# Performance work log

Hardware: AMD Instinct MI355X
Metric: run time of the kernel (lower is better)

Reference implementation:

```python
import jax
import jax.numpy as jnp
from jax import lax
import numpy as np

D_MODEL = 1024
BATCH = 16
SEQ = 2048
DEPTH = 2

HEAD_DIM = 64
LRU_WIDTH = D_MODEL // 2
LRU_BLOCKS = 8
LRU_BLOCK_DIM = LRU_WIDTH // LRU_BLOCKS
CONV_WIDTH = 4
LRU_C = 8.0
NSA_HEADS = D_MODEL // 128
NSA_KV_HEADS = 2
NSA_GROUP = NSA_HEADS // NSA_KV_HEADS
NSA_WIDTH = NSA_HEADS * HEAD_DIM
NSA_KV_WIDTH = NSA_KV_HEADS * HEAD_DIM
CMP_LEN = 32
CMP_STRIDE = 16
SLC_LEN = 64
N_SELECT = 16
WINDOW = 512
SLC_Q_CHUNK = 32
FOX_HEADS = D_MODEL // 128
FOX_WIDTH = FOX_HEADS * HEAD_DIM
Q_BLOCK = 128
D_MIX = LRU_WIDTH + NSA_WIDTH + FOX_WIDTH
IN_SPLITS = (LRU_WIDTH, LRU_WIDTH,
             NSA_WIDTH, NSA_KV_WIDTH, NSA_KV_WIDTH, NSA_KV_WIDTH, NSA_KV_WIDTH, NSA_KV_WIDTH, NSA_KV_WIDTH,
             3 * NSA_HEADS, NSA_WIDTH,
             FOX_WIDTH, FOX_WIDTH, FOX_WIDTH, FOX_HEADS, FOX_WIDTH)
D_IN = sum(IN_SPLITS)
IN_OFFSETS = tuple(int(o) for o in np.cumsum(IN_SPLITS)[:-1])
NORM_EPS = 1e-6
NEG_INF = -1e30
FORCE_SCORE = 1e9
ATTN_SCALE = HEAD_DIM ** -0.5


def rmsnorm(x, g):
    x32 = x.astype(jnp.float32)
    y = x32 * lax.rsqrt(jnp.mean(x32 * x32, axis=-1, keepdims=True) + NORM_EPS)
    return (y * g.astype(jnp.float32)).astype(x.dtype)


def split_heads(t, n_heads):
    return t.reshape(t.shape[0], t.shape[1], n_heads, HEAD_DIM)


def safe_softmax(s, mask):
    s = jnp.where(mask, s.astype(jnp.float32), NEG_INF)
    m = jnp.max(s, axis=-1, keepdims=True)
    e = jnp.where(mask, jnp.exp(s - m), 0.0)
    return e / jnp.maximum(jnp.sum(e, axis=-1, keepdims=True), 1e-30)


def linear_combine(c1, c2):
    a1, b1 = c1
    a2, b2 = c2
    return a1 * a2, a2 * b1 + b2


def rglru_group(u, z, conv_w, conv_b, wa, ba, wx, bx, lam):
    bsz, seq, width = u.shape
    u_pad = jnp.pad(u, ((0, 0), (CONV_WIDTH - 1, 0), (0, 0)))
    xc = conv_b + sum(u_pad[:, k:k + seq] * conv_w[k] for k in range(CONV_WIDTH))
    xh = xc.reshape(bsz, seq, LRU_BLOCKS, LRU_BLOCK_DIM)
    r = jax.nn.sigmoid(jnp.einsum('bshi,hij->bshj', xh, wa).reshape(bsz, seq, width) + ba)
    i = jax.nn.sigmoid(jnp.einsum('bshi,hij->bshj', xh, wx).reshape(bsz, seq, width) + bx)
    log_a = -LRU_C * r.astype(jnp.float32) * jax.nn.softplus(-lam.astype(jnp.float32))
    a = jnp.exp(log_a)
    b = jnp.sqrt(-jnp.expm1(2.0 * log_a)) * (i * xc).astype(jnp.float32)
    _, h = lax.associative_scan(linear_combine, (a, b), axis=1)
    return h.astype(u.dtype) * jax.nn.silu(z)


def nsa_compressed(q, kc, vc, pe_k, pe_v, wck, wcv, k_g):
    bsz, seq = kc.shape[0], kc.shape[1]
    n_cmp = (seq - CMP_LEN) // CMP_STRIDE + 1
    n_slc = seq // SLC_LEN
    starts = jnp.arange(n_cmp) * CMP_STRIDE
    tok = starts[:, None] + jnp.arange(CMP_LEN)[None, :]
    k_cmp = jnp.einsum('bnlgd,lde->bnge', kc[:, tok] + pe_k[:, None, :], wck)
    v_cmp = jnp.einsum('bnlgd,lde->bnge', vc[:, tok] + pe_v[:, None, :], wcv)
    k_cmp = rmsnorm(k_cmp, k_g)
    qg = q.reshape(bsz, seq, NSA_KV_HEADS, NSA_GROUP, HEAD_DIM)
    s = jnp.einsum('bsgrd,bngd->bgrsn', qg, k_cmp) * ATTN_SCALE
    t = jnp.arange(seq)
    mask = (starts + CMP_LEN - 1)[None, :] <= t[:, None]
    p = safe_softmax(s, mask)
    o = jnp.einsum('bgrsn,bngd->bsgrd', p, v_cmp).reshape(bsz, seq, NSA_HEADS, HEAD_DIM)
    slc_starts = jnp.arange(n_slc) * SLC_LEN
    overlap = ((starts[:, None] <= slc_starts[None, :] + SLC_LEN - 1)
               & (starts[:, None] + CMP_LEN - 1 >= slc_starts[None, :])).astype(jnp.float32)
    importance = jnp.einsum('bgrsn,nj->bgsj', p, overlap)
    return o.astype(q.dtype), importance


def nsa_selected(q, ks, vs, importance):
    bsz, seq = ks.shape[0], ks.shape[1]
    n_slc = seq // SLC_LEN
    k_sel = min(N_SELECT, n_slc)
    t = jnp.arange(seq)
    blk_t = t // SLC_LEN
    j = jnp.arange(n_slc)
    valid = j[None, :] <= blk_t[:, None]
    forced = (j[None, :] == 0) | (j[None, :] == blk_t[:, None]) | (j[None, :] == blk_t[:, None] - 1)
    score = jnp.where(valid, jnp.where(forced, FORCE_SCORE, importance), NEG_INF)
    vals, idx = lax.top_k(score, k_sel)
    sel_ok = vals > 0.5 * NEG_INF
    ks_blk = ks.reshape(bsz, n_slc, SLC_LEN, NSA_KV_HEADS, HEAD_DIM).transpose(0, 3, 1, 2, 4)
    vs_blk = vs.reshape(bsz, n_slc, SLC_LEN, NSA_KV_HEADS, HEAD_DIM).transpose(0, 3, 1, 2, 4)
    n_chunk = seq // SLC_Q_CHUNK
    q_c = q.reshape(bsz, n_chunk, SLC_Q_CHUNK, NSA_KV_HEADS, NSA_GROUP, HEAD_DIM).transpose(1, 0, 2, 3, 4, 5)
    idx_c = idx.reshape(bsz, NSA_KV_HEADS, n_chunk, SLC_Q_CHUNK, k_sel).transpose(2, 0, 1, 3, 4)
    ok_c = sel_ok.reshape(bsz, NSA_KV_HEADS, n_chunk, SLC_Q_CHUNK, k_sel).transpose(2, 0, 1, 3, 4)
    t_c = t.reshape(n_chunk, SLC_Q_CHUNK)
    bi = jnp.arange(bsz)[:, None, None, None]
    gi = jnp.arange(NSA_KV_HEADS)[None, :, None, None]

    def chunk(args):
        qb, ib, okb, tb = args
        kk = ks_blk[bi, gi, ib]
        vv = vs_blk[bi, gi, ib]
        s = jnp.einsum('bcgrd,bgcknd->bgrckn', qb, kk) * ATTN_SCALE
        pos = ib[..., None] * SLC_LEN + jnp.arange(SLC_LEN)
        mask = okb[..., None] & (pos <= tb[None, None, :, None, None])
        s = s.reshape(bsz, NSA_KV_HEADS, NSA_GROUP, SLC_Q_CHUNK, k_sel * SLC_LEN)
        mask = mask.reshape(bsz, NSA_KV_HEADS, 1, SLC_Q_CHUNK, k_sel * SLC_LEN)
        p = safe_softmax(s, mask)
        vv = vv.reshape(bsz, NSA_KV_HEADS, SLC_Q_CHUNK, k_sel * SLC_LEN, HEAD_DIM)
        return jnp.einsum('bgrcm,bgcmd->bcgrd', p, vv).astype(q.dtype)

    o = lax.map(chunk, (q_c, idx_c, ok_c, t_c))
    return o.transpose(1, 0, 2, 3, 4, 5).reshape(bsz, seq, NSA_HEADS, HEAD_DIM)


def nsa_window(q, kw, vw):
    bsz, seq = kw.shape[0], kw.shape[1]
    n_blk = seq // Q_BLOCK
    span = Q_BLOCK + WINDOW
    k_pad = jnp.pad(kw, ((0, 0), (WINDOW, 0), (0, 0), (0, 0)))
    v_pad = jnp.pad(vw, ((0, 0), (WINDOW, 0), (0, 0), (0, 0)))
    q_b = q.reshape(bsz, n_blk, Q_BLOCK, NSA_KV_HEADS, NSA_GROUP, HEAD_DIM).transpose(1, 0, 2, 3, 4, 5)

    def blk(args):
        b_idx, qb = args
        start = b_idx * Q_BLOCK
        kb = lax.dynamic_slice_in_dim(k_pad, start, span, axis=1)
        vb = lax.dynamic_slice_in_dim(v_pad, start, span, axis=1)
        t = start + jnp.arange(Q_BLOCK)
        s_pos = start - WINDOW + jnp.arange(span)
        diff = t[:, None] - s_pos[None, :]
        mask = (s_pos[None, :] >= 0) & (diff >= 0) & (diff < WINDOW)
        s = jnp.einsum('bqgrd,bkgd->bgrqk', qb, kb) * ATTN_SCALE
        p = safe_softmax(s, mask)
        return jnp.einsum('bgrqk,bkgd->bqgrd', p, vb).astype(q.dtype)

    o = lax.map(blk, (jnp.arange(n_blk), q_b))
    return o.transpose(1, 0, 2, 3, 4, 5).reshape(bsz, seq, NSA_HEADS, HEAD_DIM)


def nsa_group(q, kc, vc, ks, vs, kw, vw, gate_logits, z, q_g, k_g, pe_k, pe_v, wck, wcv, gate_b):
    bsz, seq = q.shape[0], q.shape[1]
    q = rmsnorm(split_heads(q, NSA_HEADS), q_g)
    kc, vc, ks, vs, kw, vw = (split_heads(t, NSA_KV_HEADS) for t in (kc, vc, ks, vs, kw, vw))
    o_cmp, importance = nsa_compressed(q, kc, vc, pe_k, pe_v, wck, wcv, k_g[0])
    o_slc = nsa_selected(q, rmsnorm(ks, k_g[1]), vs, importance)
    o_win = nsa_window(q, rmsnorm(kw, k_g[2]), vw)
    g = jax.nn.sigmoid(gate_logits + gate_b).reshape(bsz, seq, NSA_HEADS, 3)
    o = g[..., 0:1] * o_cmp + g[..., 1:2] * o_slc + g[..., 2:3] * o_win
    return o.reshape(bsz, seq, NSA_WIDTH).astype(z.dtype) * jax.nn.silu(z)


def fox_group(q, k, v, f_logits, z, q_g, k_g, f_b):
    bsz, seq = q.shape[0], q.shape[1]
    q = rmsnorm(split_heads(q, FOX_HEADS), q_g)
    k = rmsnorm(split_heads(k, FOX_HEADS), k_g)
    v = split_heads(v, FOX_HEADS)
    log_f = jax.nn.log_sigmoid(f_logits.astype(jnp.float32) + f_b.astype(jnp.float32))
    c = jnp.cumsum(log_f, axis=1).transpose(0, 2, 1)
    n_blk = seq // Q_BLOCK
    q_b = q.reshape(bsz, n_blk, Q_BLOCK, FOX_HEADS, HEAD_DIM).transpose(1, 0, 2, 3, 4)
    c_b = c.reshape(bsz, FOX_HEADS, n_blk, Q_BLOCK).transpose(2, 0, 1, 3)
    s_pos = jnp.arange(seq)

    def blk(args):
        b_idx, qb, cb = args
        t = b_idx * Q_BLOCK + jnp.arange(Q_BLOCK)
        s = (jnp.einsum('bqhd,bshd->bhqs', qb, k).astype(jnp.float32) * ATTN_SCALE
             + cb[..., None] - c[:, :, None, :])
        mask = s_pos[None, :] <= t[:, None]
        p = safe_softmax(s, mask)
        return jnp.einsum('bhqs,bshd->bqhd', p, v).astype(q.dtype)

    o = lax.map(blk, (jnp.arange(n_blk), q_b, c_b))
    o = o.transpose(1, 0, 2, 3, 4).reshape(bsz, seq, FOX_WIDTH)
    return o.astype(z.dtype) * jax.nn.silu(z)


def hybrid_layer(x, norm_g, w_in, w_out, conv_w, conv_b, lru_wa, lru_ba, lru_wx, lru_bx, lru_lambda,
                 nsa_q_g, nsa_k_g, cmp_pe_k, cmp_pe_v, cmp_wk, cmp_wv, nsa_gate_b,
                 fox_q_g, fox_k_g, fox_f_b):
    h = rmsnorm(x, norm_g)
    proj = jnp.einsum('bsd,de->bse', h, w_in)
    (lru_u, lru_z, nsa_q, nsa_kc, nsa_vc, nsa_ks, nsa_vs, nsa_kw, nsa_vw, nsa_gl, nsa_z,
     fox_q, fox_k, fox_v, fox_fl, fox_z) = jnp.split(proj, IN_OFFSETS, axis=-1)
    y_lru = rglru_group(lru_u, lru_z, conv_w, conv_b, lru_wa, lru_ba, lru_wx, lru_bx, lru_lambda)
    y_nsa = nsa_group(nsa_q, nsa_kc, nsa_vc, nsa_ks, nsa_vs, nsa_kw, nsa_vw, nsa_gl, nsa_z,
                      nsa_q_g, nsa_k_g, cmp_pe_k, cmp_pe_v, cmp_wk, cmp_wv, nsa_gate_b)
    y_fox = fox_group(fox_q, fox_k, fox_v, fox_fl, fox_z, fox_q_g, fox_k_g, fox_f_b)
    y = jnp.concatenate([y_lru, y_nsa, y_fox], axis=-1)
    return x + jnp.einsum('bse,ed->bsd', y, w_out)


def setup_inputs(seed: int = 0) -> dict:
    key = jax.random.key(seed)
    ks = jax.random.split(key, 22)
    f32 = jnp.float32
# ... rest of the reference not shown
```

## Files before the change

### kernel.hip

```cpp
#define DUP 0
#include <hip/hip_runtime.h>
#include <hip/hip_cooperative_groups.h>
#include <stdint.h>
#include <stdio.h>
namespace cg = cooperative_groups;

#define DI __device__ __forceinline__
typedef unsigned short bf16_t;
typedef short bf16x8 __attribute__((ext_vector_type(8)));
typedef float f32x4 __attribute__((ext_vector_type(4)));
typedef float f32x16 __attribute__((ext_vector_type(16)));
typedef unsigned u32x4 __attribute__((ext_vector_type(4)));
typedef unsigned u32x2 __attribute__((ext_vector_type(2)));

constexpr int NB = 16, SEQ = 2048, DM = 1024, NT = NB * SEQ;
constexpr int DIN = 4896, DMIX = 1536, PP = 4864, NPAD = 5120;
constexpr int C_U = 0, C_Z = 512, C_NQ = 1024, C_KC = 1536, C_VC = 1664, C_KS = 1792, C_VS = 1920, C_KW = 2048, C_VW = 2176,
              C_NZ = 2304, C_FQ = 2816, C_FK = 3328, C_FV = 3840, C_FZ = 4352;
constexpr float LOG2E = 1.4426950408889634f, QS = 0.125f * LOG2E, EPS = 1e-6f;

constexpr size_t WS_P = 0;
constexpr size_t WS_HY = WS_P + (size_t)NT * PP * 2;
constexpr size_t WS_H = WS_HY + (size_t)NT * DMIX * 2;
constexpr size_t WS_SS = WS_H + (size_t)NT * DM * 2;
constexpr size_t WS_GL = WS_SS + (size_t)NT * 4;
constexpr size_t WS_WIN = WS_GL + (size_t)NT * 32 * 4;
constexpr size_t WS_WOUT = WS_WIN + (size_t)2 * NPAD * DM * 2;
constexpr size_t WS_WA = WS_WOUT + (size_t)2 * DM * DMIX * 2;
constexpr size_t WS_WX = WS_WA + 131072;
constexpr size_t WS_WCK = WS_WX + 131072;
constexpr size_t WS_WCV = WS_WCK + 524288;
constexpr size_t WS_BKV = WS_WCV + 524288;
constexpr size_t WS_BND = WS_BKV + 1024;
constexpr size_t WS_GAINS = WS_BKV + 2048;
constexpr size_t WS_C2 = WS_BKV + 8192;
constexpr size_t WS_KCMP = WS_C2 + (size_t)NB * 8 * SEQ * 4;
constexpr size_t WS_VCMP = WS_KCMP + 524288;
constexpr size_t WS_CTL = WS_VCMP + 524288;
constexpr size_t WS_CTL_BYTES = 16384;
constexpr size_t WS_END = WS_CTL + WS_CTL_BYTES;

constexpr int LDS_BYTES = 143360;

struct Args { const float* in[21]; float* out; unsigned char* ws; int ph_lo, ph_hi; };
enum { I_X = 0, I_NG, I_WIN, I_WOUT, I_CW, I_CB, I_WA, I_BA, I_WX, I_BX, I_LAM, I_NQG, I_NKG, I_PEK, I_PEV, I_WCK, I_WCV, I_GB, I_FQG, I_FKG, I_FFB };

DI int opaque_tid() { int t = threadIdx.x; asm volatile("" : "+v"(t)); return t; }
DI unsigned f2bf(float f) { unsigned u = __float_as_uint(f); return (u + 0x7fffu + ((u >> 16) & 1u)) >> 16; }
DI float bf2f(unsigned h) { return __uint_as_float(h << 16); }
DI unsigned pk2(float lo, float hi) { return f2bf(lo) | (f2bf(hi) << 16); }
DI float wave_sum(float v) { for (int o = 32; o; o >>= 1) v += __shfl_xor(v, o); return v; }
DI float sigmoidf_(float x) { return 1.f / (1.f + __expf(-x)); }
DI float siluf_(float x) { return x / (1.f + __expf(-x)); }
DI void unpack8(u32x4 r, float* f) {
#pragma unroll
    for (int i = 0; i < 4; ++i) { f[2 * i] = bf2f(r[i] & 0xffffu); f[2 * i + 1] = bf2f(r[i] >> 16); }
}

DI int win_col(int pc) {
    if (pc < 2304) return pc; if (pc < 4352) return pc + 24; if (pc < 4864) return pc + 32;
    if (pc < 4888) return 2304 + pc - 4864; if (pc < 4896) return 4376 + pc - 4888; return -1;
}
DI void wtile(const float* src, int ldsrc, bf16_t* dst, int K, int n0, int k0, int mode, float* t) {
    const int tid = opaque_tid();
#pragma unroll
    for (int i = 0; i < 8; ++i) {
        int kk = (tid >> 6) + 8 * i, nn = tid & 63, n = n0 + nn; int oc = mode ? win_col(n) : n;
        t[kk * 65 + nn] = oc >= 0 ? src[(size_t)(k0 + kk) * ldsrc + oc] : 0.f;
    }
    __syncthreads();
    {   const int nn = tid >> 3, k8 = (tid & 7) * 8; u32x4 w;
#pragma unroll
        for (int i = 0; i < 4; ++i) w[i] = pk2(t[(k8 + 2 * i) * 65 + nn], t[(k8 + 2 * i + 1) * 65 + nn]);
        *(u32x4*)(dst + (size_t)(n0 + nn) * K + k0 + k8) = w; }
    __syncthreads();
}
DI void wtile4(const float* src, int ldsrc, bf16_t* dst, int K, int n0, int k0, int mode, float* t  ) {
    const int tid = opaque_tid();
#pragma unroll
    for (int i = 0; i < 8; ++i)
#pragma unroll
        for (int q = 0; q < 4; ++q) {
            const int kk = (tid >> 6) + 8 * i, nn = (tid & 63) + 64 * q, n = n0 + nn; const int oc = mode ? win_col(n) : n;
            t[kk * 257 + nn] = oc >= 0 ? src[(size_t)(k0 + kk) * ldsrc + oc] : 0.f;
        }
    __syncthreads();
#pragma unroll
    for (int q = 0; q < 4; ++q) { const int nn = (tid >> 3) + 64 * q, k8 = (tid & 7) * 8; u32x4 w;
#pragma unroll
        for (int i = 0; i < 4; ++i) w[i] = pk2(t[(k8 + 2 * i) * 257 + nn], t[(k8 + 2 * i + 1) * 257 + nn]);
        *(u32x4*)(dst + (size_t)(n0 + nn) * K + k0 + k8) = w; }
    __syncthreads();
}
DI void phase_wprep(const Args& a, float* ldsf) {
    unsigned char* ws = a.ws;
    constexpr int PER = 320 + 96 + 8 + 8 + 32 + 32 + 2;
    for (int u = blockIdx.x; u < 2 * PER; u += gridDim.x) {
        int l = u / PER, r = u % PER;
        if (r < 320 && l == 1 && gridDim.x >= 256) continue;
        if (r < 320) { wtile4(a.in[I_WIN] + (size_t)l * DM * DIN, DIN, (bf16_t*)(ws + WS_WIN) + (size_t)l * NPAD * DM, DM, (r % 20) * 256, (r / 20) * 64, 1, ldsf); continue; }
        r -= 320;
        if (r < 96) { wtile4(a.in[I_WOUT] + (size_t)l * DMIX * DM, DM, (bf16_t*)(ws + WS_WOUT) + (size_t)l * DM * DMIX, DMIX, (r % 4) * 256, (r / 4) * 64, 0, ldsf); continue; }
        r -= 96;
        if (r < 8) { wtile(a.in[I_WA] + (size_t)(l * 8 + r) * 4096, 64, (bf16_t*)(ws + WS_WA) + (size_t)(l * 8 + r) * 4096, 64, 0, 0, 0, ldsf); continue; }
        r -= 8;
        if (r < 8) { wtile(a.in[I_WX] + (size_t)(l * 8 + r) * 4096, 64, (bf16_t*)(ws + WS_WX) + (size_t)(l * 8 + r) * 4096, 64, 0, 0, 0, ldsf); continue; }
        r -= 8;
        if (r < 32) { wtile(a.in[I_WCK] + (size_t)l * 131072, 64, (bf16_t*)(ws + WS_WCK) + (size_t)l * 131072, 2048, 0, r * 64, 0, ldsf); continue; }
        r -= 32;
        if (r < 32) { wtile(a.in[I_WCV] + (size_t)l * 131072, 64, (bf16_t*)(ws + WS_WCV) + (size_t)l * 131072, 2048, 0, r * 64, 0, ldsf); continue; }
        r -= 32;
        {
            const float* pe = a.in[r ? I_PEV : I_PEK] + (size_t)l * 2048; const float* w = a.in[r ? I_WCV : I_WCK] + (size_t)l * 131072;
            const int e = threadIdx.x & 63, part = threadIdx.x >> 6; float s = 0.f;
#pragma unroll 16
            for (int k = part * 256; k < part * 256 + 256; ++k) s += pe[k] * w[(size_t)k * 64 + e];
            ldsf[part * 64 + e] = s; __syncthreads();
            if (threadIdx.x < 64) { float t = 0.f; for (int p = 0; p < 8; ++p) t += ldsf[p * 64 + e]; ((float*)(ws + WS_BKV))[(l * 2 + r) * 64 + e] = t; }
            if (r == 1 && threadIdx.x < 64) { float* gn = (float*)(ws + WS_GAINS) + l * 320;
                gn[e] = a.in[I_NQG][l * 64 + e] * QS; gn[64 + e] = a.in[I_NKG][(l * 3 + 1) * 64 + e]; gn[128 + e] = a.in[I_NKG][(l * 3 + 2) * 64 + e]; gn[192 + e] = a.in[I_FQG][l * 64 + e] * QS; gn[256 + e] = a.in[I_FKG][l * 64 + e]; }
            if (r == 0 && threadIdx.x < 64) {
                float gq = fabsf(a.in[I_NQG][l * 64 + e]), k0 = fabsf(a.in[I_NKG][(l * 3 + 0) * 64 + e]), k1 = fabsf(a.in[I_NKG][(l * 3 + 1) * 64 + e]), k2 = fabsf(a.in[I_NKG][(l * 3 + 2) * 64 + e]);
                float fq = fabsf(a.in[I_FQG][l * 64 + e]), fk = fabsf(a.in[I_FKG][l * 64 + e]);
                for (int o = 32; o; o >>= 1) { gq = fmaxf(gq, __shfl_xor(gq, o)); k0 = fmaxf(k0, __shfl_xor(k0, o)); k1 = fmaxf(k1, __shfl_xor(k1, o)); k2 = fmaxf(k2, __shfl_xor(k2, o)); fq = fmaxf(fq, __shfl_xor(fq, o)); fk = fmaxf(fk, __shfl_xor(fk, o)); }
                if (e == 0) { float* bnd = (float*)(ws + WS_BND) + l * 4; bnd[0] = QS * 64.f * gq * k0 * 1.01f + 0.5f; bnd[1] = QS * 64.f * gq * k1 * 1.01f + 0.5f; bnd[2] = QS * 64.f * gq * k2 * 1.01f + 0.5f; bnd[3] = QS * 64.f * fq * fk * 1.01f + 0.5f; }
            }
            __syncthreads();
        }
    }
}

DI void win1_late(const Args& a, float* ldsf) {
    if (gridDim.x < 256 || blockIdx.x < 128) return;
    for (int r = (int)blockIdx.x - 128; r < 1280; r += (int)gridDim.x - 128)
        wtile(a.in[I_WIN] + (size_t)DM * DIN, DIN, (bf16_t*)(a.ws + WS_WIN) + (size_t)NPAD * DM, DM, (r % 80) * 64, (r / 80) * 64, 1, ldsf);
}

DI void phase_rms(const float* x, const float* g, bf16_t* H) {
    const int tid_ = opaque_tid(); const int lane = tid_ & 63, wid = tid_ >> 6;
    const int stride = gridDim.x * 8;
    int row = blockIdx.x * 8 + wid;
    f32x4 v[4], vn[4];
    if (row < NT) {
#pragma unroll
        for (int i = 0; i < 4; ++i) vn[i] = ((const f32x4*)(x + (size_t)row * DM))[lane + 64 * i];
    }
    for (; row < NT; row += stride) {
#pragma unroll
        for (int i = 0; i < 4; ++i) v[i] = vn[i];
        if (row + stride < NT) {
#pragma unroll
            for (int i = 0; i < 4; ++i) vn[i] = ((const f32x4*)(x + (size_t)(row + stride) * DM))[lane + 64 * i];
        }
        float ss = 0.f;
#pragma unroll
        for (int i = 0; i < 4; ++i) ss += v[i][0] * v[i][0] + v[i][1] * v[i][1] + v[i][2] * v[i][2] + v[i][3] * v[i][3];
        ss = wave_sum(ss);
        const float r = rsqrtf(ss * (1.f / DM) + EPS);
#pragma unroll
        for (int i = 0; i < 4; ++i) {
            const f32x4 gg = ((const f32x4*)g)[lane + 64 * i];
            u32x2 o; o[0] = pk2(v[i][0] * r * gg[0], v[i][1] * r * gg[1]); o[1] = pk2(v[i][2] * r * gg[2], v[i][3] * r * gg[3]);
            *(u32x2*)(H + (size_t)row * DM + (lane + 64 * i) * 4) = o;
        }
    }
}

namespace pg8 {
#define PG8_LAS __attribute__((address_space(3)))
typedef unsigned short bf16_t;
typedef short bf16x8 __attribute__((ext_vector_type(8)));
typedef float f32x4 __attribute__((ext_vector_type(4)));
typedef unsigned u32x4 __attribute__((ext_vector_type(4)));
constexpr int BM = 256, BK = 64, HALF = 128, HTB = HALF * BK * 2  , STAGE_BYTES = 8 * HTB, NXCD = 8, WGM = 8;

__host__ __device__ __forceinline__ int lds_byte(int r, int c) { const int st = (r >> 4) * 2 + (c >> 5), rr = r & 15, cc = c & 31, ob = rr * 64 + cc * 2; return st * 1024 + (ob ^ (((ob >> 9) & 1) << 5)); }
__host__ __device__ __forceinline__ void stage_rc(int b, int& R, int& C) { const int st = b / 1024, sb = b % 1024, swz = sb ^ (((sb >> 9) & 1) << 5); R = (st >> 1) * 16 + swz / 64; C = (st & 1) * 32 + (swz % 64) / 2; }
__host__ __device__ __forceinline__ int perm32(int rho) { const int n = rho >> 4, i = rho & 15; return 8 * (i >> 2) + 4 * n + (i & 3); }

struct Unit { int pm, pn; };
struct Gemm { const bf16_t* A; const bf16_t* Bt; int M, N, K; };

struct StaticOrder {
    int nM, nN, nwg, G, c;
    __host__ __device__ void init(int M, int N, int G_, int c_) { nM = M / BM; nN = N / BM; nwg = nM * nN; G = G_; c = c_; }
    __host__ __device__ bool next(int i, Unit& u) const {
        const long L = (long)i * G + c; if (L >= nwg) return false;
        int wgid = (int)L; { const int q = nwg / NXCD, r = nwg % NXCD, xcd = wgid % NXCD, off = wgid / NXCD; wgid = (xcd < r ? xcd * (q + 1) : r * (q + 1) + (xcd - r) * q) + off; }
        const int nig = WGM * nN, gid = wgid / nig, fm = gid * WGM, gsz = (nM - fm) < WGM ? (nM - fm) : WGM;
        u.pm = fm + ((wgid % nig) % gsz); u.pn = (wgid % nig) / gsz; return true;
    }
    __device__ __forceinline__ void a_ready(const Unit&) const {}
    __device__ __forceinline__ void done(const Unit&) const {}
};
__device__ __forceinline__ unsigned cvt_pk_bf16(float lo, float hi) { unsigned r; asm volatile("v_cvt_pk_bf16_f32 %0, %1, %2" : "=v"(r) : "v"(lo), "v"(hi)); return r; }

struct EpiProjF {
    static constexpr bool PERM = true, AFTER_DRAIN = false;
    bf16_t* P; const float* ss; PG8_LAS float* xs  ; const float* gains  ;
    __device__ __forceinline__ void operator()(const f32x4 (&acc)[2][2][4][2], const Unit& u, int wr, int wc, int fr, int fq) const {
        const int row0 = u.pm * BM + wr * 64 + fr;
        const int col0 = u.pn * BM + wc * 32 + 8 * fq;
        const int pn = u.pn, wid = wr * 4 + wc;
        const bool need = (pn == 4) | (pn == 5) | (pn == 7) | (pn == 8) | ((pn >= 11) & (pn <= 14));
        float hs[2][4][2];
        if (need) {
#pragma unroll
            for (int ai = 0; ai < 2; ++ai)
#pragma unroll
                for (int m = 0; m < 4; ++m)
#pragma unroll
                    for (int bj = 0; bj < 2; ++bj) { const f32x4 v0 = acc[ai][bj][m][0], v1 = acc[ai][bj][m][1];
                        float s = v0[0] * v0[0] + v0[1] * v0[1] + v0[2] * v0[2] + v0[3] * v0[3] + v1[0] * v1[0] + v1[1] * v1[1] + v1[2] * v1[2] + v1[3] * v1[3];
                        s += __shfl_xor(s, 16); s += __shfl_xor(s, 32);
                        hs[ai][m][bj] = s;
                        if (fq == 0) xs[(((wid * 2 + ai) * 4 + m) * 2 + bj) * 16 + fr] = s; }
            asm volatile("s_waitcnt lgkmcnt(0)" ::: "memory");
            __builtin_amdgcn_s_barrier();
        }
        const int kind = (pn <= 5) ? 0 : (pn == 7) ? 1 : (pn == 8) ? 2 : (pn <= 12) ? 3 : 4;
#pragma unroll
        for (int bj = 0; bj < 2; ++bj) {
            const bool hn = need && !((pn == 7 || pn == 8) && bj == 1);
            f32x4 g0 = (f32x4){1.f, 1.f, 1.f, 1.f}, g1 = g0;
            if (hn) { g0 = *(const f32x4*)(gains + kind * 64 + (wc & 1) * 32 + 8 * fq); g1 = *(const f32x4*)(gains + kind * 64 + (wc & 1) * 32 + 8 * fq + 4); }
#pragma unroll
            for (int ai = 0; ai < 2; ++ai)
#pragma unroll
                for (int m = 0; m < 4; ++m) { const int row = row0 + ai * HALF + m * 16;
                    const float rr = ss ? rsqrtf(ss[row] * (1.f / 1024) + 1e-6f) : 1.f;
                    float rs = rr;
                    if (hn) { const float tot = (hs[ai][m][bj] + xs[((((wid ^ 1) * 2 + ai) * 4 + m) * 2 + bj) * 16 + fr]) * rr * rr; rs = rr * rsqrtf(tot * (1.f / 64) + 1e-6f); }
                    const f32x4 v0 = acc[ai][bj][m][0] * rs * g0, v1 = acc[ai][bj][m][1] * rs * g1;
                    u32x4 w; w.x = cvt_pk_bf16(v0[0], v0[1]); w.y = cvt_pk_bf16(v0[2], v0[3]); w.z = cvt_pk_bf16(v1[0], v1[1]); w.w = cvt_pk_bf16(v1[2], v1[3]);
                    *(u32x4*)(P + (size_t)row * 4864 + col0 + bj * HALF) = w; }
        }
    }
};
struct EpiOutF {
    static constexpr bool PERM = true, AFTER_DRAIN = false;
    const float* res; float* out; bf16_t* Hn; const float* g; float* ss;
    __device__ __forceinline__ void operator()(const f32x4 (&acc)[2][2][4][2], const Unit& u, int wr, int wc, int fr, int fq) const {
        const int row0 = u.pm * BM + wr * 64 + fr, col0 = u.pn * BM + wc * 32 + 8 * fq;
#pragma unroll
        for (int ai = 0; ai < 2; ++ai)
#pragma unroll
            for (int m = 0; m < 4; ++m) { const int row = row0 + ai * HALF + m * 16; const size_t off = (size_t)row * 1024 + col0;
                float sq = 0.f;
#pragma unroll
                for (int bj = 0; bj < 2; ++bj) { unsigned w[4];
#pragma unroll
                    for (int n = 0; n < 2; ++n) { const f32x4 o = *(const f32x4*)(res + off + bj * HALF + 4 * n) + acc[ai][bj][m][n];
                        *(f32x4*)(out + off + bj * HALF + 4 * n) = o;
                        if (Hn) { sq += o[0] * o[0] + o[1] * o[1] + o[2] * o[2] + o[3] * o[3]; const f32x4 h = o * *(const f32x4*)(g + col0 + bj * HALF + 4 * n);
                            w[2 * n] = cvt_pk_bf16(h[0], h[1]); w[2 * n + 1] = cvt_pk_bf16(h[2], h[3]); } }
                    if (Hn) *(u32x4*)(Hn + off + bj * HALF) = (u32x4){w[0], w[1], w[2], w[3]};
                    __builtin_amdgcn_sched_barrier(0); }
                if (Hn) { sq += __shfl_xor(sq, 16); sq += __shfl_xor(sq, 32); if (fq == 0) atomicAdd(ss + row, sq); } }
    }
};

template <class Epi, class Sched, bool ALIGN_EPI = false, bool SP2 = false>
__device__ __forceinline__ void gemm_phase(PG8_LAS unsigned char* lds, const Gemm g, const Sched& S, const Epi& E) {
    int tid = threadIdx.x; asm volatile("" : "+v"(tid));
    const int wid = __builtin_amdgcn_readfirstlane(tid >> 6), lane = tid & 63, wr = wid >> 2, wc = wid & 3, fr = lane & 15, fq = lane >> 4;
    const int K = g.K, nt = K / BK;
    unsigned voffA[2], voffB[2];
#pragma unroll
    for (int i = 0; i < 2; ++i) { int R, C; stage_rc(tid * 16 + i * 8192, R, C); const int Rb = Epi::PERM ? ((R & ~31) + perm32(R & 31)) : R;
        voffA[i] = (unsigned)(R * K + C) * 2u; voffB[i] = (unsigned)(Rb * K + C) * 2u; }
    const size_t kstep = (size_t)(BK * 2);
    const size_t hstep = (size_t)HALF * K * 2;
    const size_t tstep = 2 * hstep;
    const unsigned ldsw = (unsigned)wid * 1024u;
    const int aoff = lds_byte(wr * 64 + fr, fq * 8), boff = lds_byte(wc * 32 + fr, fq * 8);
#define PG8_SA(b, h) (((b) * 2 + (h)) * HTB)
#define PG8_SB(b, h) ((4 + (b) * 2 + (h)) * HTB)
#define PG8_STAGE(bufoff, gbase, voff) do { _Pragma("unroll") for (int _i = 0; _i < 2; ++_i) \
        __builtin_amdgcn_global_load_lds((const unsigned*)((const char*)(gbase) + (voff)[_i]), (PG8_LAS unsigned*)(lds + (bufoff) + ldsw + _i * 8192), 16, 0, 0); } while (0)
#define PG8_LDA(dst, b, h) do { _Pragma("unroll") for (int m = 0; m < 4; ++m) _Pragma("unroll") for (int k = 0; k < 2; ++k) dst[m][k] = *(const PG8_LAS bf16x8*)(lds + PG8_SA(b, h) + aoff + m * 2048 + k * 1024); } while (0)
#define PG8_LDB(dst, b, h) do { _Pragma("unroll") for (int n = 0; n < 2; ++n) _Pragma("unroll") for (int k = 0; k < 2; ++k) dst[n][k] = *(const PG8_LAS bf16x8*)(lds + PG8_SB(b, h) + boff + n * 2048 + k * 1024); } while (0)
#define PG8_MMA(ai, bj, At, Bt) do { __builtin_amdgcn_s_setprio(1); _Pragma("unroll") for (int m = 0; m < 4; ++m) _Pragma("unroll") for (int n = 0; n < 2; ++n) _Pragma("unroll") for (int k = 0; k < 2; ++k) \
        acc[ai][bj][m][n] = __builtin_amdgcn_mfma_f32_16x16x32_bf16(Bt[n][k], At[m][k], acc[ai][bj][m][n], 0, 0, 0); __builtin_amdgcn_s_setprio(0); } while (0)
#define PG8_WAIT_V(n) asm volatile("s_waitcnt vmcnt(" #n ")" ::: "memory")
#define PG8_WAIT_L(n) asm volatile("s_waitcnt lgkmcnt(" #n ")" ::: "memory")
#define PG8_BAR __builtin_amdgcn_s_barrier()
#define PG8_SCHED __builtin_amdgcn_sched_barrier(0)
    Unit cur, nxt; int ui = 0;
    if (!S.next(0, cur)) return;
    f32x4 acc[2][2][4][2];
#pragma unroll
    for (int a = 0; a < 2; ++a)
#pragma unroll
        for (int b = 0; b < 2; ++b)
#pragma unroll
            for (int m = 0; m < 4; ++m)
#pragma unroll
                for (int n = 0; n < 2; ++n) acc[a][b][m][n] = (f32x4){0.f, 0.f, 0.f, 0.f};
    bf16x8 At[4][2], B0[2][2], B1[2][2];
    const char* cA = (const char*)g.A + (size_t)cur.pm * tstep; const char* cB = (const char*)g.Bt + (size_t)cur.pn * tstep;
    S.a_ready(cur);
    if constexpr (SP2) {
        PG8_STAGE(PG8_SB(0, 0), cB, voffB); PG8_STAGE(PG8_SB(0, 1), cB + hstep, voffB); PG8_STAGE(PG8_SA(0, 0), cA, voffA); PG8_STAGE(PG8_SA(0, 1), cA + hstep, voffA);
        if (wr == 1) PG8_BAR;
        PG8_WAIT_V(2); PG8_BAR;
        PG8_STAGE(PG8_SB(1, 0), cB + kstep, voffB); PG8_STAGE(PG8_SA(1, 0), cA + kstep, voffA); PG8_STAGE(PG8_SB(1, 1), cB + hstep + kstep, voffB);
        PG8_WAIT_V(6); PG8_BAR;
    } else {
        PG8_STAGE(PG8_SB(0, 0), cB, voffB); PG8_STAGE(PG8_SA(0, 0), cA, voffA); PG8_STAGE(PG8_SB(0, 1), cB + hstep, voffB); PG8_STAGE(PG8_SA(0, 1), cA + hstep, voffA);
        if (wr == 1) PG8_BAR;
        PG8_WAIT_V(4); PG8_BAR;
        PG8_STAGE(PG8_SB(1, 0), cB + kstep, voffB); PG8_STAGE(PG8_SA(1, 0), cA + kstep, voffA); PG8_STAGE(PG8_SB(1, 1), cB + hstep + kstep, voffB);
        PG8_WAIT_V(6); PG8_BAR;
    }
    for (;;) {
        const bool has_next = S.next(ui + 1, nxt);
        const char* nA = has_next ? (const char*)g.A + (size_t)nxt.pm * tstep : cA; const char* nB = has_next ? (const char*)g.Bt + (size_t)nxt.pn * tstep : cB;
        for (int t = 0; t < nt; t += 2) {
            const bool last = (t == nt - 2);
            const char* a1 = cA + (size_t)(t + 1) * kstep;
            const char* a2 = last ? nA : cA + (size_t)(t + 2) * kstep; const char* b2 = last ? nB : cB + (size_t)(t + 2) * kstep;
            const char* a3 = a2 + kstep; const char* b3 = b2 + kstep;
            if (last && has_next) S.a_ready(nxt);
            if constexpr (SP2) {
            PG8_LDB(B0, 0, 0); PG8_LDB(B1, 0, 1); PG8_SCHED; PG8_LDA(At, 0, 0); PG8_STAGE(PG8_SA(1, 1), a1 + hstep, voffA);
            PG8_WAIT_V(8); PG8_WAIT_L(0); PG8_BAR; PG8_MMA(0, 0, At, B0); PG8_MMA(0, 1, At, B1); PG8_BAR; PG8_SCHED;
            PG8_LDA(At, 0, 1); PG8_STAGE(PG8_SB(0, 0), b2, voffB); PG8_STAGE(PG8_SB(0, 1), b2 + hstep, voffB); PG8_STAGE(PG8_SA(0, 0), a2, voffA);
            PG8_WAIT_V(8); PG8_WAIT_L(0); PG8_BAR; PG8_MMA(1, 0, At, B0); PG8_MMA(1, 1, At, B1); PG8_BAR; PG8_SCHED;
            PG8_LDB(B0, 1, 0); PG8_LDB(B1, 1, 1); PG8_SCHED; PG8_LDA(At, 1, 0); PG8_STAGE(PG8_SA(0, 1), a2 + hstep, voffA);
            PG8_WAIT_V(8); PG8_WAIT_L(0); PG8_BAR; PG8_MMA(0, 0, At, B0); PG8_MMA(0, 1, At, B1); PG8_BAR; PG8_SCHED;
            PG8_LDA(At, 1, 1); PG8_STAGE(PG8_SB(1, 0), b3, voffB); PG8_STAGE(PG8_SB(1, 1), b3 + hstep, voffB); PG8_STAGE(PG8_SA(1, 0), a3, voffA);
            PG8_WAIT_V(8); PG8_WAIT_L(0); PG8_BAR; PG8_MMA(1, 0, At, B0); PG8_MMA(1, 1, At, B1); PG8_BAR; PG8_SCHED;
            } else {
            PG8_LDB(B0, 0, 0); PG8_SCHED; PG8_LDA(At, 0, 0); PG8_STAGE(PG8_SA(1, 1), a1 + hstep, voffA);
            PG8_WAIT_L(8); PG8_BAR; PG8_WAIT_L(0); PG8_MMA(0, 0, At, B0); PG8_BAR; PG8_SCHED;
            PG8_LDB(B1, 0, 1); PG8_STAGE(PG8_SB(0, 0), b2, voffB);
            PG8_BAR; PG8_WAIT_L(0); PG8_MMA(0, 1, At, B1); PG8_BAR;
            PG8_LDA(At, 0, 1); PG8_STAGE(PG8_SA(0, 0), a2, voffA);
            PG8_BAR; PG8_WAIT_L(0); PG8_MMA(1, 0, At, B0); PG8_BAR; PG8_SCHED;
            PG8_STAGE(PG8_SB(0, 1), b2 + hstep, voffB);
            PG8_WAIT_V(6); PG8_BAR; PG8_MMA(1, 1, At, B1); PG8_BAR;
            PG8_LDB(B0, 1, 0); PG8_SCHED; PG8_LDA(At, 1, 0); PG8_STAGE(PG8_SA(0, 1), a2 + hstep, voffA);
            PG8_WAIT_L(8); PG8_BAR; PG8_WAIT_L(0); PG8_MMA(0, 0, At, B0); PG8_BAR; PG8_SCHED;
            PG8_LDB(B1, 1, 1); PG8_STAGE(PG8_SB(1, 0), b3, voffB);
            PG8_BAR; PG8_WAIT_L(0); PG8_MMA(0, 1, At, B1); PG8_BAR;
            PG8_LDA(At, 1, 1); PG8_STAGE(PG8_SA(1, 0), a3, voffA);
            PG8_BAR; PG8_WAIT_L(0); PG8_MMA(1, 0, At, B0); PG8_BAR; PG8_SCHED;
            PG8_STAGE(PG8_SB(1, 1), b3 + hstep, voffB);
            PG8_WAIT_V(6); PG8_BAR; PG8_MMA(1, 1, At, B1); PG8_BAR;
            }
        }
        if constexpr (ALIGN_EPI) { if (wr == 0) PG8_BAR; }
        if constexpr (!Epi::AFTER_DRAIN) { E(acc, cur, wr, wc, fr, fq); S.done(cur); }
        if (!has_next) break;
#pragma unroll
        for (int a = 0; a < 2; ++a)
#pragma unroll
            for (int b = 0; b < 2; ++b)
#pragma unroll
                for (int m = 0; m < 4; ++m)
#pragma unroll
                    for (int n = 0; n < 2; ++n) acc[a][b][m][n] = (f32x4){0.f, 0.f, 0.f, 0.f};
        cur = nxt; cA = nA; cB = nB; ++ui;
        if constexpr (ALIGN_EPI) { if (wr == 1) PG8_BAR; }
    }
    PG8_WAIT_V(0);
    if constexpr (!ALIGN_EPI) { if (wr == 0) PG8_BAR; }
    PG8_BAR;
    if constexpr (Epi::AFTER_DRAIN) { E.fused(acc, cur, wr, wc, fr, fq, lds, wid, lane); S.done(cur); }
#undef PG8_SA
#undef PG8_SB
#undef PG8_STAGE
#undef PG8_LDA
#undef PG8_LDB
#undef PG8_MMA
#undef PG8_WAIT_V
#undef PG8_WAIT_L
#undef PG8_BAR
#undef PG8_SCHED
}
}


DI void gates_gemm(const bf16_t* H, const bf16_t* WgT  , float* GL, const float* ss, bool upper_half_only) {
    const int tid_ = opaque_tid(); const int lane = tid_ & 63, wid = tid_ >> 6, r32 = lane & 31, hi = lane >> 5;
    const int nb = (upper_half_only && gridDim.x >= 256) ? (int)gridDim.x - 128 : (int)gridDim.x, b0 = (int)gridDim.x - nb;
    if ((int)blockIdx.x < b0) return;
    for (int u = ((int)blockIdx.x - b0) + nb * wid; u < NT / 32; u += nb * 8) {
        const bf16_t* ap = H + (size_t)(u * 32 + r32) * DM + hi * 8; const bf16_t* bp = WgT + (size_t)r32 * DM + hi * 8;
        f32x16 acc;
#pragma unroll
        for (int i = 0; i < 16; ++i) acc[i] = 0.f;
#pragma unroll 8
        for (int k = 0; k < DM; k += 16) acc = __builtin_amdgcn_mfma_f32_32x32x16_bf16(*(const bf16x8*)(ap + k), *(const bf16x8*)(bp + k), acc, 0, 0, 0);
#pragma unroll
        for (int i = 0; i < 16; ++i) { const int row = u * 32 + (i & 3) + 8 * (i >> 2) + 4 * hi; const float rs = ss ? rsqrtf(ss[row] * (1.f / 1024) + EPS) : 1.f; GL[(size_t)row * 32 + r32] = acc[i] * rs; }
    }
}

DI float log_sigmoid_(float x) { return fminf(x, 0.f) - log1pf(__expf(-fabsf(x))); }
DI void prep_cumsum(const Args& a, int l, float* LS) {
    const float* GL = (const float*)(a.ws + WS_GL); float* C2 = (float*)(a.ws + WS_C2);
    const int tid = opaque_tid(), lane = tid & 63, wid = tid >> 6;
    for (int b = blockIdx.x; b < NB; b += gridDim.x) {
        __syncthreads();
#pragma unroll
        for (int i = 0; i < 4; ++i) {
            const int t = tid + 512 * i;
            const f32x4 v0 = *(const f32x4*)(GL + (size_t)(b * SEQ + t) * 32 + 24), v1 = *(const f32x4*)(GL + (size_t)(b * SEQ + t) * 32 + 28);
#pragma unroll
            for (int h = 0; h < 4; ++h) { LS[h * 2112 + (t >> 5) * 33 + (t & 31)] = log_sigmoid_(v0[h] + a.in[I_FFB][l * 8 + h]); LS[(h + 4) * 2112 + (t >> 5) * 33 + (t & 31)] = log_sigmoid_(v1[h] + a.in[I_FFB][l * 8 + 4 + h]); }
// ... 392 lines not shown
        {   const bf16_t* W = mat ? WXl : WAl;
            f32x4 acc[4];
#pragma unroll
            for (int nt = 0; nt < 4; ++nt) acc[nt] = (f32x4){0.f, 0.f, 0.f, 0.f};
#pragma unroll
            for (int ks = 0; ks < 2; ++ks) {
                const bf16x8 af = *(const bf16x8*)(XB + (16 * strip + fr) * 72 + ks * 32 + fq * 8);
#pragma unroll
                for (int nt = 0; nt < 4; ++nt) { const bf16x8 bw = *(const bf16x8*)(W + (16 * nt + fr) * 72 + ks * 32 + fq * 8); acc[nt] = __builtin_amdgcn_mfma_f32_16x16x32_bf16(af, bw, acc[nt], 0, 0, 0); }
            }
            float* Gm = G + mat * 64 * 65;
#pragma unroll
            for (int nt = 0; nt < 4; ++nt)
#pragma unroll
                for (int i = 0; i < 4; ++i) Gm[(16 * strip + 4 * fq + i) * 65 + 16 * nt + fr] = acc[nt][i];
        }
        __syncthreads();
        {   const bf16_t* pz = P + (size_t)(b * SEQ + t0 + sg * 8) * PP + C_Z + chg;
            bf16_t zr[8];
#pragma unroll
            for (int k = 0; k < 8; ++k) zr[k] = pz[(size_t)k * PP];
            float av[8], bv[8]; float A = 1.f, Bc = 0.f;
#pragma unroll
            for (int k = 0; k < 8; ++k) {
                const int tk = sg * 8 + k;
                const float r = fsig(G[tk * 65 + ch] + ba), ig = fsig(G[64 * 65 + tk * 65 + ch] + bx), xcv = XF[tk * 64 + ch];
                const float la = r * sp8;
                av[k] = __expf(la); bv[k] = sqrtf(neg_expm1(2.f * la)) * (ig * xcv);
                Bc = av[k] * Bc + bv[k]; A *= av[k];
            }
            SA[sg * 64 + ch] = A; SB[sg * 64 + ch] = Bc;
            __syncthreads();
            float hs = CY[(tile & 1) * 64 + ch];
            for (int s = 0; s < sg; ++s) hs = SA[s * 64 + ch] * hs + SB[s * 64 + ch];
            bf16_t* py = Y + (size_t)(b * SEQ + t0 + sg * 8) * DMIX + chg;
#pragma unroll
            for (int k = 0; k < 8; ++k) { hs = av[k] * hs + bv[k]; py[(size_t)k * DMIX] = (bf16_t)f2bf(hs * siluf_(bf2f(zr[k]))); }
            if (sg == 7) CY[((tile & 1) ^ 1) * 64 + ch] = hs;
        }
    }
    __syncthreads();
}


template <bool ONLINE> DI void phase_mix(const Args& a, int l, unsigned char* lds, int cofs = 0, bool only_lru = false) {
    unsigned* ctr = (unsigned*)(a.ws + WS_CTL) + l * 16 + cofs;
    volatile int* UNIT = (volatile int*)(lds + A_UNIT);
    if (blockIdx.x < 128) lru_unit(a, l, lds, blockIdx.x >> 3, blockIdx.x & 7);
    if (only_lru) return;
    __syncthreads();
    if (threadIdx.x == 0) UNIT[0] = (int)atomicAdd(ctr, 1u);
    __syncthreads();
    for (int u = UNIT[0]; u < 1024; ) {
        int nxt = 0; if (threadIdx.x == 0) nxt = (int)atomicAdd(ctr, 1u);
        nsa_unit<ONLINE>(a, l, lds, (u & 31) >> 1, u & 1, 31 - (u >> 5));
        if (threadIdx.x == 0) UNIT[0] = nxt;
        __syncthreads();
        u = UNIT[0];
    }
    __syncthreads();
    if (threadIdx.x == 0) UNIT[0] = (int)atomicAdd(ctr + 1, 1u);
    __syncthreads();
    for (int u = UNIT[0]; u < 1024; ) {
        int nxt = 0; if (threadIdx.x == 0) nxt = (int)atomicAdd(ctr + 1, 1u);
        fox_unit<ONLINE>(a, l, lds, (u & 127) >> 3, u & 7, 7 - (u >> 7));
        if (threadIdx.x == 0) UNIT[0] = nxt;
        __syncthreads();
        u = UNIT[0];
    }
}

#define XB_TMO      128
#define XB_XCNT(j)  (256  + 64 * (j))
#define XB_XSUB(j)  (1280 + 64 * (j))
#define XB_XGEN(j)  (2304 + 64 * (j))
#define XB_TOP      3328
#define XB_TOPGEN   3392
#define XCD_BAR_WORDS 3456
#define XB_SPIN_CAP (1u << 18)
DI unsigned xb_ld(unsigned* p)              { return __hip_atomic_load(p, __ATOMIC_RELAXED, __HIP_MEMORY_SCOPE_AGENT); }
DI unsigned xb_add(unsigned* p, unsigned v) { return __hip_atomic_fetch_add(p, v, __ATOMIC_RELAXED, __HIP_MEMORY_SCOPE_AGENT); }
DI unsigned xb_xcc_id() { return (unsigned)__builtin_amdgcn_s_getreg((3 << 11) | 20) & 0xFu; }
#define XB_SPIN(cond, bar) do { unsigned _sp = 0; while (cond) { __builtin_amdgcn_s_sleep(1); \
    if ((++_sp & 255u) == 0u) { if (xb_ld(&(bar)[XB_TMO])) break; if (_sp > XB_SPIN_CAP) { atomicAdd(&(bar)[XB_TMO], 1u); break; } } } } while (0)
struct XcdBarrier { unsigned* bar; unsigned x; volatile LAS3 unsigned* st; };
DI XcdBarrier xcd_barrier_post(unsigned* bar, volatile LAS3 unsigned* st) {
    XcdBarrier b; b.bar = bar; b.x = xb_xcc_id(); b.st = st;
    if (threadIdx.x == 0) (void)xb_add(&bar[XB_XCNT(b.x)], 1u);
    return b;
}
DI void xcd_barrier_complete(unsigned* bar, unsigned x, unsigned& nloc, unsigned& nx) {
    const unsigned G = gridDim.x * gridDim.y * gridDim.z;
    unsigned sum, cnt, mine, sp = 0u;
    for (;;) {
        sum = 0u; cnt = 0u; mine = 0u;
#pragma unroll
        for (unsigned j = 0; j < 16; ++j) { const unsigned c = xb_ld(&bar[XB_XCNT(j)]); sum += c; cnt += (c > 0u) ? 1u : 0u; mine = (j == x) ? c : mine; }
        if (sum == G) break;
        __builtin_amdgcn_s_sleep(1);
        if ((++sp & 255u) == 0u) { if (xb_ld(&bar[XB_TMO])) break; if (sp > XB_SPIN_CAP) { atomicAdd(&bar[XB_TMO], 1u); break; } }
    }
    nloc = mine > 0u ? mine : 1u; nx = cnt > 0u ? cnt : 1u;
}
DI void xcd_barrier(const XcdBarrier& b) {
    asm volatile("s_waitcnt vmcnt(0)" ::: "memory");
    __syncthreads();
    if (threadIdx.x == 0) {
        unsigned* bar = b.bar;
        __builtin_amdgcn_s_waitcnt(0);
        unsigned nloc = b.st[0], nx = b.st[1];
        if (nloc == 0u) { xcd_barrier_complete(bar, b.x, nloc, nx); b.st[0] = nloc; b.st[1] = nx; }
        const unsigned old = xb_add(&bar[XB_XSUB(b.x)], 1u);
        const unsigned gen = old / nloc;
        if (old + 1u == (gen + 1u) * nloc) {
            __builtin_amdgcn_fence(__ATOMIC_RELEASE, "agent");
            asm volatile("s_waitcnt vmcnt(0)" ::: "memory");
            const unsigned og = xb_add(&bar[XB_TOP], 1u);
            const unsigned tg = og / nx;
            if (og + 1u == (tg + 1u) * nx) xb_add(&bar[XB_TOPGEN], 1u);
            else XB_SPIN(xb_ld(&bar[XB_TOPGEN]) == tg, bar);
            __builtin_amdgcn_fence(__ATOMIC_ACQUIRE, "agent");
            xb_add(&bar[XB_XGEN(b.x)], 1u);
            asm volatile("s_waitcnt vmcnt(0)" ::: "memory");
        } else {
            XB_SPIN(xb_ld(&bar[XB_XGEN(b.x)]) == gen, bar);
            __builtin_amdgcn_fence(__ATOMIC_ACQUIRE, "agent");
            asm volatile("s_waitcnt vmcnt(0)" ::: "memory");
        }
    }
    __syncthreads();
}

#ifndef DUP
#define DUP 0
#endif
#define LP_PTRS unsigned char* ws = a.ws; bf16_t* P = (bf16_t*)(ws + WS_P); bf16_t* HY = (bf16_t*)(ws + WS_HY); bf16_t* H = (bf16_t*)(ws + WS_H); float* SS = (float*)(ws + WS_SS); float* GL = (float*)(ws + WS_GL); const float* xin = L ? a.out : a.in[I_X]; (void)P; (void)HY; (void)H; (void)SS; (void)GL; (void)xin
template <int L> DI void layer_phases(const Args& a, const XcdBarrier& bar, unsigned char* lds) {
    {   LP_PTRS; const bf16_t* W = (const bf16_t*)(ws + WS_WIN) + (size_t)L * NPAD * DM;
        pg8::Gemm g{H, W, NT, PP, DM}; pg8::StaticOrder S; S.init(NT, PP, (int)gridDim.x, (int)blockIdx.x);
        pg8::EpiProjF E{P, L ? SS : nullptr, (PG8_LAS float*)((PG8_LAS unsigned char*)lds + pg8::STAGE_BYTES), (const float*)(ws + WS_GAINS) + L * 320}; pg8::gemm_phase<pg8::EpiProjF, pg8::StaticOrder, true, true>((PG8_LAS unsigned char*)lds, g, S, E);
        gates_gemm(H, W + (size_t)PP * DM, GL, L ? SS : nullptr, L == 1);
        if (L == 0) { __syncthreads(); win1_late(a, (float*)lds); }
        if (DUP == 2 && L == 0) { xcd_barrier(bar); pg8::gemm_phase<pg8::EpiProjF, pg8::StaticOrder, true, true>((PG8_LAS unsigned char*)lds, g, S, E); gates_gemm(H, W + (size_t)PP * DM, GL, L ? SS : nullptr, false); } }
    xcd_barrier(bar);
    {   LP_PTRS; prep_cumsum(a, L, (float*)lds); prep_compress(a, L, P);
        if (DUP == 3 && L == 0) { xcd_barrier(bar); prep_cumsum(a, L, (float*)lds); prep_compress(a, L, P); } }
    xcd_barrier(bar);
    {   const float* bnd = (const float*)(a.ws + WS_BND) + L * 4;
        const bool online = fmaxf(fmaxf(bnd[0], bnd[1]), fmaxf(bnd[2], bnd[3])) > 60.f;
        if (online) phase_mix<true>(a, L, lds); else phase_mix<false>(a, L, lds);
        if (DUP == 4 && L == 0) { xcd_barrier(bar); phase_mix<false>(a, L, lds, 4); } }
    xcd_barrier(bar);
    {   LP_PTRS; pg8::Gemm g{HY, (const bf16_t*)(ws + WS_WOUT) + (size_t)L * DM * DMIX, NT, DM, DMIX}; pg8::StaticOrder S; S.init(NT, DM, (int)gridDim.x, (int)blockIdx.x);
        pg8::EpiOutF E{xin, a.out, L ? nullptr : H, a.in[I_NG] + DM, SS}; pg8::gemm_phase<pg8::EpiOutF, pg8::StaticOrder, true, true>((PG8_LAS unsigned char*)lds, g, S, E); }
}
__global__ void __launch_bounds__(512, 2) mk(Args a) {
    extern __shared__ __attribute__((aligned(16))) unsigned char lds[];
    __shared__ unsigned xb_st[2];
    cg::grid_group grid = cg::this_grid();
    if (threadIdx.x < 2) xb_st[threadIdx.x] = 0u;
    __syncthreads();
    const XcdBarrier bar = xcd_barrier_post((unsigned*)(a.ws + WS_CTL + 1024), (volatile LAS3 unsigned*)xb_st);
    phase_wprep(a, (float*)lds);
    phase_rms(a.in[I_X], a.in[I_NG], (bf16_t*)(a.ws + WS_H));
    for (int i = blockIdx.x * 512 + threadIdx.x; i < NT; i += gridDim.x * 512) ((float*)(a.ws + WS_SS))[i] = 0.f;
    if (DUP == 8) { grid.sync(); phase_wprep(a, (float*)lds); phase_rms(a.in[I_X], a.in[I_NG], (bf16_t*)(a.ws + WS_H)); }
    if (a.ph_lo < 0) grid.sync();
    xcd_barrier(bar);
    layer_phases<0>(a, bar, lds);
    xcd_barrier(bar);
    layer_phases<1>(a, bar, lds);
}

extern "C" void kernel_launch(void* const* d_in, const int* in_sizes, int n_in, void* d_out, int out_size, void* d_ws, size_t ws_size, hipStream_t stream) {
    static int grid = 0;
    if (grid == 0) {
        if (n_in != 21 || ws_size < WS_END) { fprintf(stderr, "kernel_launch: unexpected n_in %d / ws_size %zu (need %zu)\n", n_in, ws_size, (size_t)WS_END); grid = -1; return; }
        int dev = 0, cus = 0, per_cu = 0;
        (void)hipGetDevice(&dev); (void)hipDeviceGetAttribute(&cus, hipDeviceAttributeMultiprocessorCount, dev);
        (void)hipFuncSetAttribute((const void*)mk, hipFuncAttributeMaxDynamicSharedMemorySize, LDS_BYTES);
        (void)hipOccupancyMaxActiveBlocksPerMultiprocessor(&per_cu, (const void*)mk, 512, LDS_BYTES);
        if (per_cu < 1) { fprintf(stderr, "kernel_launch: occupancy query says %d blocks/CU\n", per_cu); per_cu = 1; }
        if (per_cu > 1) per_cu = 1;
        grid = cus * per_cu;
        (void)hipGetLastError();
    }
    if (grid < 0) return;
    if (hipMemsetAsync((char*)d_ws + WS_CTL, 0, WS_CTL_BYTES, stream) != hipSuccess) { fprintf(stderr, "kernel_launch: memset failed\n"); return; }
    Args a{};
    for (int i = 0; i < 21; ++i) a.in[i] = (const float*)d_in[i];
    a.out = (float*)d_out; a.ws = (unsigned char*)d_ws; a.ph_lo = 0; a.ph_hi = 13;
    void* args[] = {&a};
    hipError_t e = hipLaunchCooperativeKernel((const void*)mk, dim3(grid), dim3(512), args, LDS_BYTES, stream);
    if (e != hipSuccess) fprintf(stderr, "cooperative launch failed: %s (grid %d)\n", hipGetErrorString(e), grid);
}
```

Baseline: 1.852 ms.

## Keep layer-0 residual in bf16 and fold layer-1 norm gain into weights

Layer 0's output GEMM epilogue now writes only a bf16 copy of the residual stream (un-gained) instead of both an fp32 output and a gained bf16 normalized input. Layer 1 reads that bf16 tensor as its residual, and the layer-1 RMSNorm gain is folded into the rows of the layer-1 input-projection weights during weight prep. This removes a full fp32 write and read of the intermediate activation. The cost is that the residual carried between layers is rounded to bf16, which lowers accuracy. Weight prep also moves from 256-wide tiles back to 64-wide tiles.

Measured after the change: 1.819 ms. About the same (-1.8%).

```diff
diff --git a/kernel.hip b/kernel.hip
--- a/kernel.hip
+++ b/kernel.hip
@@ -61,12 +61,12 @@
     if (pc < 2304) return pc; if (pc < 4352) return pc + 24; if (pc < 4864) return pc + 32;
     if (pc < 4888) return 2304 + pc - 4864; if (pc < 4896) return 4376 + pc - 4888; return -1;
 }
-DI void wtile(const float* src, int ldsrc, bf16_t* dst, int K, int n0, int k0, int mode, float* t) {
+DI void wtile(const float* src, int ldsrc, bf16_t* dst, int K, int n0, int k0, int mode, float* t, const float* rowg = nullptr) {
     const int tid = opaque_tid();
 #pragma unroll
     for (int i = 0; i < 8; ++i) {
         int kk = (tid >> 6) + 8 * i, nn = tid & 63, n = n0 + nn; int oc = mode ? win_col(n) : n;
-        t[kk * 65 + nn] = oc >= 0 ? src[(size_t)(k0 + kk) * ldsrc + oc] : 0.f;
+        t[kk * 65 + nn] = oc >= 0 ? src[(size_t)(k0 + kk) * ldsrc + oc] * (rowg ? rowg[k0 + kk] : 1.f) : 0.f;
     }
     __syncthreads();
     {   const int nn = tid >> 3, k8 = (tid & 7) * 8; u32x4 w;
@@ -75,33 +75,16 @@
         *(u32x4*)(dst + (size_t)(n0 + nn) * K + k0 + k8) = w; }
     __syncthreads();
 }
-DI void wtile4(const float* src, int ldsrc, bf16_t* dst, int K, int n0, int k0, int mode, float* t  ) {
-    const int tid = opaque_tid();
-#pragma unroll
-    for (int i = 0; i < 8; ++i)
-#pragma unroll
-        for (int q = 0; q < 4; ++q) {
-            const int kk = (tid >> 6) + 8 * i, nn = (tid & 63) + 64 * q, n = n0 + nn; const int oc = mode ? win_col(n) : n;
-            t[kk * 257 + nn] = oc >= 0 ? src[(size_t)(k0 + kk) * ldsrc + oc] : 0.f;
-        }
-    __syncthreads();
-#pragma unroll
-    for (int q = 0; q < 4; ++q) { const int nn = (tid >> 3) + 64 * q, k8 = (tid & 7) * 8; u32x4 w;
-#pragma unroll
-        for (int i = 0; i < 4; ++i) w[i] = pk2(t[(k8 + 2 * i) * 257 + nn], t[(k8 + 2 * i + 1) * 257 + nn]);
-        *(u32x4*)(dst + (size_t)(n0 + nn) * K + k0 + k8) = w; }
-    __syncthreads();
-}
 DI void phase_wprep(const Args& a, float* ldsf) {
     unsigned char* ws = a.ws;
-    constexpr int PER = 320 + 96 + 8 + 8 + 32 + 32 + 2;
+    constexpr int PER = 1280 + 384 + 8 + 8 + 32 + 32 + 2;
     for (int u = blockIdx.x; u < 2 * PER; u += gridDim.x) {
         int l = u / PER, r = u % PER;
-        if (r < 320 && l == 1 && gridDim.x >= 256) continue;
-        if (r < 320) { wtile4(a.in[I_WIN] + (size_t)l * DM * DIN, DIN, (bf16_t*)(ws + WS_WIN) + (size_t)l * NPAD * DM, DM, (r % 20) * 256, (r / 20) * 64, 1, ldsf); continue; }
-        r -= 320;
-        if (r < 96) { wtile4(a.in[I_WOUT] + (size_t)l * DMIX * DM, DM, (bf16_t*)(ws + WS_WOUT) + (size_t)l * DM * DMIX, DMIX, (r % 4) * 256, (r / 4) * 64, 0, ldsf); continue; }
-        r -= 96;
+        if (r < 1280 && l == 1 && gridDim.x >= 256) continue;
+        if (r < 1280) { wtile(a.in[I_WIN] + (size_t)l * DM * DIN, DIN, (bf16_t*)(ws + WS_WIN) + (size_t)l * NPAD * DM, DM, (r % 80) * 64, (r / 80) * 64, 1, ldsf, l ? a.in[I_NG] + DM : nullptr); continue; }
+        r -= 1280;
+        if (r < 384) { wtile(a.in[I_WOUT] + (size_t)l * DMIX * DM, DM, (bf16_t*)(ws + WS_WOUT) + (size_t)l * DM * DMIX, DMIX, (r % 16) * 64, (r / 16) * 64, 0, ldsf); continue; }
+        r -= 384;
         if (r < 8) { wtile(a.in[I_WA] + (size_t)(l * 8 + r) * 4096, 64, (bf16_t*)(ws + WS_WA) + (size_t)(l * 8 + r) * 4096, 64, 0, 0, 0, ldsf); continue; }
         r -= 8;
         if (r < 8) { wtile(a.in[I_WX] + (size_t)(l * 8 + r) * 4096, 64, (bf16_t*)(ws + WS_WX) + (size_t)(l * 8 + r) * 4096, 64, 0, 0, 0, ldsf); continue; }
@@ -133,7 +116,7 @@
 DI void win1_late(const Args& a, float* ldsf) {
     if (gridDim.x < 256 || blockIdx.x < 128) return;
     for (int r = (int)blockIdx.x - 128; r < 1280; r += (int)gridDim.x - 128)
-        wtile(a.in[I_WIN] + (size_t)DM * DIN, DIN, (bf16_t*)(a.ws + WS_WIN) + (size_t)NPAD * DM, DM, (r % 80) * 64, (r / 80) * 64, 1, ldsf);
+        wtile(a.in[I_WIN] + (size_t)DM * DIN, DIN, (bf16_t*)(a.ws + WS_WIN) + (size_t)NPAD * DM, DM, (r % 80) * 64, (r / 80) * 64, 1, ldsf, a.in[I_NG] + DM);
 }
 
 DI void phase_rms(const float* x, const float* g, bf16_t* H) {
@@ -239,7 +222,7 @@
 };
 struct EpiOutF {
     static constexpr bool PERM = true, AFTER_DRAIN = false;
-    const float* res; float* out; bf16_t* Hn; const float* g; float* ss;
+    const float* res32; const bf16_t* res16; float* out32; bf16_t* out16; float* ss;
     __device__ __forceinline__ void operator()(const f32x4 (&acc)[2][2][4][2], const Unit& u, int wr, int wc, int fr, int fq) const {
         const int row0 = u.pm * BM + wr * 64 + fr, col0 = u.pn * BM + wc * 32 + 8 * fq;
 #pragma unroll
@@ -248,15 +231,19 @@
             for (int m = 0; m < 4; ++m) { const int row = row0 + ai * HALF + m * 16; const size_t off = (size_t)row * 1024 + col0;
                 float sq = 0.f;
 #pragma unroll
-                for (int bj = 0; bj < 2; ++bj) { unsigned w[4];
-#pragma unroll
-                    for (int n = 0; n < 2; ++n) { const f32x4 o = *(const f32x4*)(res + off + bj * HALF + 4 * n) + acc[ai][bj][m][n];
-                        *(f32x4*)(out + off + bj * HALF + 4 * n) = o;
-                        if (Hn) { sq += o[0] * o[0] + o[1] * o[1] + o[2] * o[2] + o[3] * o[3]; const f32x4 h = o * *(const f32x4*)(g + col0 + bj * HALF + 4 * n);
-                            w[2 * n] = cvt_pk_bf16(h[0], h[1]); w[2 * n + 1] = cvt_pk_bf16(h[2], h[3]); } }
-                    if (Hn) *(u32x4*)(Hn + off + bj * HALF) = (u32x4){w[0], w[1], w[2], w[3]};
+                for (int bj = 0; bj < 2; ++bj) {
+                    f32x4 r0, r1;
+                    if (res16) { const u32x4 rb = *(const u32x4*)(res16 + off + bj * HALF);
+                        r0 = (f32x4){__uint_as_float(rb[0] << 16), __uint_as_float(rb[0] & 0xffff0000u), __uint_as_float(rb[1] << 16), __uint_as_float(rb[1] & 0xffff0000u)};
+                        r1 = (f32x4){__uint_as_float(rb[2] << 16), __uint_as_float(rb[2] & 0xffff0000u), __uint_as_float(rb[3] << 16), __uint_as_float(rb[3] & 0xffff0000u)}; }
+                    else { r0 = *(const f32x4*)(res32 + off + bj * HALF); r1 = *(const f32x4*)(res32 + off + bj * HALF + 4); }
+                    const f32x4 o0 = r0 + acc[ai][bj][m][0], o1 = r1 + acc[ai][bj][m][1];
+                    if (out32) { *(f32x4*)(out32 + off + bj * HALF) = o0; *(f32x4*)(out32 + off + bj * HALF + 4) = o1; }
+                    if (out16) { sq += o0[0] * o0[0] + o0[1] * o0[1] + o0[2] * o0[2] + o0[3] * o0[3] + o1[0] * o1[0] + o1[1] * o1[1] + o1[2] * o1[2] + o1[3] * o1[3];
+                        u32x4 w; w.x = cvt_pk_bf16(o0[0], o0[1]); w.y = cvt_pk_bf16(o0[2], o0[3]); w.z = cvt_pk_bf16(o1[0], o1[1]); w.w = cvt_pk_bf16(o1[2], o1[3]);
+                        *(u32x4*)(out16 + off + bj * HALF) = w; }
                     __builtin_amdgcn_sched_barrier(0); }
-                if (Hn) { sq += __shfl_xor(sq, 16); sq += __shfl_xor(sq, 32); if (fq == 0) atomicAdd(ss + row, sq); } }
+                if (out16) { sq += __shfl_xor(sq, 16); sq += __shfl_xor(sq, 32); if (fq == 0) atomicAdd(ss + row, sq); } }
     }
 };
 
@@ -955,7 +942,7 @@
         if (DUP == 4 && L == 0) { xcd_barrier(bar); phase_mix<false>(a, L, lds, 4); } }
     xcd_barrier(bar);
     {   LP_PTRS; pg8::Gemm g{HY, (const bf16_t*)(ws + WS_WOUT) + (size_t)L * DM * DMIX, NT, DM, DMIX}; pg8::StaticOrder S; S.init(NT, DM, (int)gridDim.x, (int)blockIdx.x);
-        pg8::EpiOutF E{xin, a.out, L ? nullptr : H, a.in[I_NG] + DM, SS}; pg8::gemm_phase<pg8::EpiOutF, pg8::StaticOrder, true, true>((PG8_LAS unsigned char*)lds, g, S, E); }
+        pg8::EpiOutF E{L ? nullptr : a.in[I_X], L ? H : nullptr, L ? a.out : nullptr, L ? nullptr : H, SS}; pg8::gemm_phase<pg8::EpiOutF, pg8::StaticOrder, true, true>((PG8_LAS unsigned char*)lds, g, S, E); }
 }
 __global__ void __launch_bounds__(512, 2) mk(Args a) {
     extern __shared__ __attribute__((aligned(16))) unsigned char lds[];
```
